# Performance work log

Measured on AMD Instinct MI355X. Metric: run time of the kernel, lower is better.

Reference implementation:

```python
import functools
import jax, jax.numpy as jnp
from jax import lax
import numpy as np

D_MODEL = 1024
BATCH = 32
SEQ = 256
DEPTH = 4
DEC_BATCH = 8
DEC_SEQ = 2048
PAST_LEN = 512

GRID_W = 64
HEAD_DIM = 64
NA_HEADS = 8
NA_WIN_R = 8
NA_WIN_C = 16
GQA_HEADS = 8
GQA_KV_HEADS = 2
BRANCH_W = 512
N_BRANCH = 4
CONV_K = 3
POOL_WINDOWS = (2, 4, 8, 16)
POOL_GROUPS = 4
POOL_GW = BRANCH_W // POOL_GROUPS
N_EXPERTS = 16
EXPERT_FF = 1024
EC_CAPACITY = 2
Q_BLOCK = 128
ROPE_THETA = 10000.0
LN_EPS = 1e-6
RMS_EPS = 1e-6
N_MOD = 6
ADA_INIT = 0.5
DEEPNORM_ALPHA = (2 * DEPTH) ** 0.25
DEEPNORM_BETA = (8 * DEPTH) ** -0.25
NA_W = NA_HEADS * HEAD_DIM
GQA_QW = GQA_HEADS * HEAD_DIM
GQA_KW = GQA_KV_HEADS * HEAD_DIM
IN_SIZES = (NA_W, NA_W, NA_W, GQA_QW, GQA_KW, GQA_KW, BRANCH_W, BRANCH_W, BRANCH_W, BRANCH_W, N_BRANCH * D_MODEL)
IN_OFFSETS = tuple(int(v) for v in np.cumsum(IN_SIZES)[:-1])
IN_W = int(sum(IN_SIZES))


def layer_norm(x, g, b):
    xf = x.astype(jnp.float32)
    mu = jnp.mean(xf, -1, keepdims=True)
    var = jnp.mean(jnp.square(xf - mu), -1, keepdims=True)
    return ((xf - mu) * lax.rsqrt(var + LN_EPS) * g + b).astype(x.dtype)


def rms_norm(x, g):
    xf = x.astype(jnp.float32)
    return (xf * lax.rsqrt(jnp.mean(xf * xf, -1, keepdims=True) + RMS_EPS) * g).astype(x.dtype)


def adaln(cvec, w, b):
    return jnp.einsum("bd,dk->bk", jax.nn.silu(cvec), w) + b


def modulate(x, shift, scale):
    return x * (1 + scale) + shift


def _rotate(xh, ang):
    x1, x2 = jnp.split(xh.astype(jnp.float32), 2, axis=-1)
    cos = jnp.cos(ang)[None, :, None, :]
    sin = jnp.sin(ang)[None, :, None, :]
    return jnp.concatenate([x1 * cos - x2 * sin, x1 * sin + x2 * cos], -1)


def axial_rope(x):
    L = x.shape[1]
    t = jnp.arange(L)
    n_freq = HEAD_DIM // 4
    inv = ROPE_THETA ** (-jnp.arange(n_freq, dtype=jnp.float32) / n_freq)
    ang_r = (t // GRID_W).astype(jnp.float32)[:, None] * inv
    ang_c = (t % GRID_W).astype(jnp.float32)[:, None] * inv
    xr, xc = jnp.split(x, 2, axis=-1)
    return jnp.concatenate([_rotate(xr, ang_r), _rotate(xc, ang_c)], -1).astype(x.dtype)


def blocked_attention(q, k, v):
    B, Lq, H, dh = q.shape
    G = k.shape[2]
    R = H // G
    scale = dh ** -0.5
    nb = Lq // Q_BLOCK
    qb = q.reshape(B, nb, Q_BLOCK, G, R, dh).transpose(1, 0, 2, 3, 4, 5)

    def one_block(qi):
        s = jnp.einsum("bqgrd,bkgd->bgrqk", qi, k, preferred_element_type=jnp.float32) * scale
        p = jax.nn.softmax(s, axis=-1).astype(v.dtype)
        return jnp.einsum("bgrqk,bkgd->bqgrd", p, v)

    o = lax.map(one_block, qb)
    return o.transpose(1, 0, 2, 3, 4, 5).reshape(B, Lq, H * dh)


def neighbourhood_attention(q, k, v, kc, vc, rpb):
    B, L, H, dh = q.shape
    rows = L // GRID_W
    wr = min(NA_WIN_R, rows)
    wc = NA_WIN_C
    scale = dh ** -0.5
    qg = q.reshape(B, rows, GRID_W, H, dh).transpose(1, 0, 2, 3, 4)
    kg = k.reshape(B, rows, GRID_W, H, dh)
    vg = v.reshape(B, rows, GRID_W, H, dh)
    cols = np.arange(GRID_W)
    col_start = np.clip(cols - wc // 2, 0, GRID_W - wc)
    col_idx = col_start[:, None] + np.arange(wc)[None, :]
    col_rel = col_idx - cols[:, None] + (NA_WIN_C - 1)
    row_starts = jnp.asarray(np.clip(np.arange(rows) - wr // 2, 0, rows - wr), jnp.int32)
    row_ids = jnp.arange(rows, dtype=jnp.int32)

    def one_row(args):
        qr, r, rs = args
        k_rows = lax.dynamic_slice_in_dim(kg, rs, wr, axis=1)
        v_rows = lax.dynamic_slice_in_dim(vg, rs, wr, axis=1)
        k_win = k_rows[:, :, col_idx]
        v_win = v_rows[:, :, col_idx]
        row_rel = rs + jnp.arange(wr) - r + (NA_WIN_R - 1)
        bias = rpb[:, row_rel[:, None, None], col_rel[None, :, :]]
        s_loc = jnp.einsum("bqhd,biqjhd->bhqij", qr, k_win, preferred_element_type=jnp.float32) * scale
        s_loc = s_loc + bias.transpose(0, 2, 1, 3)[None]
        s_ctx = jnp.einsum("bqhd,bphd->bhqp", qr, kc, preferred_element_type=jnp.float32) * scale
        s = jnp.concatenate([s_loc.reshape(B, H, GRID_W, wr * wc), s_ctx], axis=-1)
        p = jax.nn.softmax(s, axis=-1).astype(v.dtype)
        p_loc = p[..., : wr * wc].reshape(B, H, GRID_W, wr, wc)
        p_ctx = p[..., wr * wc:]
        return (jnp.einsum("bhqij,biqjhd->bqhd", p_loc, v_win)
                + jnp.einsum("bhqp,bphd->bqhd", p_ctx, vc))

    o = lax.map(one_row, (qg, row_ids, row_starts))
    return o.transpose(1, 0, 2, 3, 4).reshape(B, L, H * dh)


def short_conv(xb, xc, xh, w, b):
    u = xc * xh
    y = lax.conv_general_dilated(u, w[:, None, :], window_strides=(1,),
                                 padding=[(CONV_K // 2, CONV_K // 2)],
                                 dimension_numbers=("NWC", "WIO", "NWC"),
                                 feature_group_count=BRANCH_W) + b
    return xb * y


def multiscale_pool(u, w_grp, scale):
    B, L, _ = u.shape
    uf = u.astype(jnp.float32)
    cs = jnp.concatenate([jnp.zeros((B, 1, BRANCH_W), jnp.float32), jnp.cumsum(uf, axis=1)], axis=1)
    t = jnp.arange(L)
    outs = []
    for g, win in enumerate(POOL_WINDOWS):
        lo = jnp.clip(t - win // 2, 0, L)
        hi = jnp.clip(t + win // 2, 0, L)
        sl = slice(g * POOL_GW, (g + 1) * POOL_GW)
        csg = cs[..., sl]
        cnt = (hi - lo).astype(jnp.float32)[None, :, None]
        outs.append((csg[:, hi] - csg[:, lo]) / cnt - uf[..., sl])
    pooled = jnp.stack(outs, axis=2).astype(u.dtype)
    mixed = jnp.einsum("blgc,gcd->blgd", pooled, w_grp)
    return mixed.reshape(B, L, BRANCH_W) * scale


def merge_branches(branches, gate_logits, w_branch, w_out):
    B, L, _ = gate_logits.shape
    bstack = jnp.stack(branches, axis=2)
    proj = jnp.einsum("blnc,ncd->blnd", bstack, w_branch)
    gates = jax.nn.sigmoid(gate_logits.reshape(B, L, N_BRANCH, D_MODEL))
    merged = jnp.sum(gates * proj, axis=2)
    return jnp.einsum("bld,de->ble", merged, w_out)


def split_inputs(h, w_in):
    return jnp.split(jnp.einsum("bld,dk->blk", h, w_in), IN_OFFSETS, axis=-1)


def mixer_context(h, p):
    B, L, _ = h.shape
    (na_q, na_k, na_v, g_q, g_k, g_v, cv_b, cv_c, cv_h, pl_u, gate_logits) = split_inputs(h, p["w_in"])
    na_q = na_q.reshape(B, L, NA_HEADS, HEAD_DIM)
    na_k = na_k.reshape(B, L, NA_HEADS, HEAD_DIM)
    na_v = na_v.reshape(B, L, NA_HEADS, HEAD_DIM)
    o_na = blocked_attention(na_q, na_k, na_v)
    g_q = rms_norm(g_q.reshape(B, L, GQA_HEADS, HEAD_DIM), p["qn_g"])
    g_k = rms_norm(g_k.reshape(B, L, GQA_KV_HEADS, HEAD_DIM), p["kn_g"])
    g_v = g_v.reshape(B, L, GQA_KV_HEADS, HEAD_DIM)
    o_gqa = blocked_attention(g_q, g_k, g_v)
    o_conv = short_conv(cv_b, cv_c, cv_h, p["conv_w"], p["conv_b"])
    o_pool = multiscale_pool(pl_u, p["pool_w"], p["pool_scale"])
    y = merge_branches((o_na, o_gqa, o_conv, o_pool), gate_logits, p["w_branch"], p["w_out"])
    return y, (na_k, na_v, g_k, g_v)


def mixer_latent(h, p, na_kc, na_vc, gqa_kc, gqa_vc):
    B, L, _ = h.shape
    (na_q, na_k, na_v, g_q, g_k, g_v, cv_b, cv_c, cv_h, pl_u, gate_logits) = split_inputs(h, p["w_in"])
    o_na = neighbourhood_attention(na_q.reshape(B, L, NA_HEADS, HEAD_DIM),
                                   na_k.reshape(B, L, NA_HEADS, HEAD_DIM),
                                   na_v.reshape(B, L, NA_HEADS, HEAD_DIM),
                                   na_kc, na_vc, p["na_rpb"])
    g_q = axial_rope(rms_norm(g_q.reshape(B, L, GQA_HEADS, HEAD_DIM), p["qn_g"]))
    g_k = axial_rope(rms_norm(g_k.reshape(B, L, GQA_KV_HEADS, HEAD_DIM), p["kn_g"]))
    g_v = g_v.reshape(B, L, GQA_KV_HEADS, HEAD_DIM)
    o_gqa = blocked_attention(g_q, jnp.concatenate([g_k, gqa_kc], axis=1),
                              jnp.concatenate([g_v, gqa_vc], axis=1))
    o_conv = short_conv(cv_b, cv_c, cv_h, p["conv_w"], p["conv_b"])
    o_pool = multiscale_pool(pl_u, p["pool_w"], p["pool_scale"])
    y = merge_branches((o_na, o_gqa, o_conv, o_pool), gate_logits, p["w_branch"], p["w_out"])
    return y, None


def expert_choice_moe(x, w_router, w_gate, w_up, w_down):
    B, L, D = x.shape
    n = B * L
    cap = EC_CAPACITY * n // N_EXPERTS
    xt = x.reshape(n, D)
    aff = jax.nn.softmax(jnp.einsum("nd,de->ne", xt, w_router, preferred_element_type=jnp.float32), axis=-1)
    g, idx = lax.top_k(aff.T, cap)
    xs = xt[idx]
    hdn = jax.nn.silu(jnp.einsum("ecd,edf->ecf", xs, w_gate)) * jnp.einsum("ecd,edf->ecf", xs, w_up)
    ye = jnp.einsum("ecf,efd->ecd", hdn, w_down) * g[..., None].astype(x.dtype)
    y = jnp.zeros_like(xt).at[idx.reshape(-1)].add(ye.reshape(-1, D))
    return y.reshape(B, L, D)


def post_norm_layer(x, mod, mix_fn, p):
    shift1, scale1, gate1, shift2, scale2, gate2 = jnp.split(mod, N_MOD, axis=-1)
    y_mix, ctx = mix_fn(modulate(x, shift1, scale1))
    x = layer_norm(DEEPNORM_ALPHA * x + gate1 * y_mix, p["ln1_g"], p["ln1_b"])
    y_ff = expert_choice_moe(modulate(x, shift2, scale2), p["w_router"], p["w_gate"], p["w_up"], p["w_down"])
    x = layer_norm(DEEPNORM_ALPHA * x + gate2 * y_ff, p["ln2_g"], p["ln2_b"])
    return x, ctx


def setup_inputs(seed: int = 0) -> dict:
    key = jax.random.key(seed)
    ks = jax.random.split(key, 32)
    nrm = lambda k, s: jax.random.normal(k, s, jnp.float32)
    D = D_MODEL
    return {
        "x_prompt": nrm(ks[0], (BATCH, SEQ, D)),
        "x_sample": nrm(ks[1], (DEC_BATCH, DEC_SEQ, D)),
        "cache_na_k": nrm(ks[2], (DEC_BATCH, DEPTH, PAST_LEN, NA_HEADS, HEAD_DIM)),
        "cache_na_v": nrm(ks[3], (DEC_BATCH, DEPTH, PAST_LEN, NA_HEADS, HEAD_DIM)),
        "cache_gqa_k": nrm(ks[4], (DEC_BATCH, DEPTH, PAST_LEN, GQA_KV_HEADS, HEAD_DIM)),
        "cache_gqa_v": nrm(ks[5], (DEC_BATCH, DEPTH, PAST_LEN, GQA_KV_HEADS, HEAD_DIM)),
        "c": nrm(ks[6], (DEC_BATCH, D)),
# ... rest of the reference not shown
```

## Files before the change

kernel.hip:

```cpp
#include <hip/hip_runtime.h>
#include <cstdio>
#include <cstdint>

#ifndef MK_ONE_LAUNCH
#define MK_ONE_LAUNCH 1
#endif

#define LAS __attribute__((address_space(3)))
typedef unsigned short bf16_t;
typedef short bf16x8 __attribute__((ext_vector_type(8)));
typedef float f32x4 __attribute__((ext_vector_type(4)));
typedef float f32x16 __attribute__((ext_vector_type(16)));
typedef unsigned u32x4 __attribute__((ext_vector_type(4)));
typedef unsigned u32x2 __attribute__((ext_vector_type(2)));

constexpr int D = 1024, NCTX = 8192, NLAT = 16384, NTOK = 24576, DEPTH = 4, INW = 8448;
constexpr int C_NAQ = 0, C_NAK = 512, C_NAV = 1024, C_GQ = 1536, C_GK = 2048, C_GV = 2176, C_CVB = 2304, C_CVC = 2816, C_CVH = 3328, C_PLU = 3840, C_GATE = 4352;
constexpr int BRW = 2048;
constexpr float ALPHA = 1.6817928305074290f;
constexpr float LOG2E = 1.4426950408889634f;
constexpr float C2 = 0.125f * 1.4426950408889634f;
constexpr size_t O_X = 0, O_SNAK = (size_t)NTOK * D, O_SNAV = O_SNAK + 16777216, O_SGK = O_SNAV + 16777216, O_SGV = O_SGK + 4194304, O_END = O_SGV + 4194304;
constexpr size_t MiB = 1u << 20;
constexpr size_t WS_CTL = 0, CTL_BYTES = 1 * MiB;
// ... 199 lines not shown
#undef PG8_SA
#undef PG8_SB
#undef PG8_STAGE
#undef PG8_STAGE_B
#undef PG8_LDA
#undef PG8_LDB
#undef PG8_MMA
#undef PG8_WAIT_V
#undef PG8_WAIT_L
#undef PG8_BAR
#undef PG8_SCHED
}

struct SchedLin {
    static constexpr bool GATHER = false;
    int G, c, nM, nN, nsub; const char* A; const char* B; int lda, K; size_t asub, bsub;
    __device__ __forceinline__ size_t a_hstep() const { return (size_t)HALF * lda * 2; }
    __device__ __forceinline__ bool next(int i, GUnit& u) const {
        const int j = i / nsub, nb = i - j * nsub; const int L = j * G + c; const int nwg = nM * nN; if (L >= nwg) return false;
        const int wg = xcd_remap(L, nwg), nig = 8 * nN, gid = wg / nig, fm = gid * 8, rem = wg - gid * nig, gsz = (nM - fm) < 8 ? (nM - fm) : 8;
        u.pm = fm + rem % gsz; u.pn = rem / gsz; u.aux = nb; u.rowbase = u.pm * BM;
        u.A = A + (size_t)u.pm * BM * lda * 2 + nb * asub; u.B = B + (size_t)u.pn * BM * K * 2 + nb * bsub; return true;
    }
    __device__ __forceinline__ unsigned a_off(const GUnit&, int row, int col) const { return (unsigned)(row * lda + col) * 2u; }
};
struct SchedGU {
    static constexpr bool GATHER = true;
    int G, c; const char* H; const char* W; const int* idx;
    __device__ __forceinline__ size_t a_hstep() const { return 0; }
    __device__ __forceinline__ bool next(int i, GUnit& u) const {
        const int L = i * G + c; if (L >= 1536) return false;
        const int wg = xcd_remap(L, 1536); int e, pm, pn, lb;
        if (wg < 1024) { e = wg >> 6; const int r = wg & 63; pm = r & 7; pn = r >> 3; lb = 16384 + e * 2048; }
        else { const int w2 = wg - 1024; e = w2 >> 5; const int r = w2 & 31; pm = r & 3; pn = r >> 2; lb = e * 1024; }
        u.pm = pm; u.pn = pn; u.aux = e; u.rowbase = lb + pm * BM; u.A = H; u.B = W + ((size_t)e * 2048 + (size_t)pn * BM) * 1024; return true;
    }
    __device__ __forceinline__ unsigned a_off(const GUnit& u, int row, int col) const { return (unsigned)(idx[u.rowbase + row] * 512 + col) * 2u; }
};
struct SchedDown {
    static constexpr bool GATHER = false;
    int G, c; const char* A; const char* W;
    __device__ __forceinline__ size_t a_hstep() const { return (size_t)HALF * 1024; }
    __device__ __forceinline__ bool next(int i, GUnit& u) const {
        const int L = i * G + c; if (L >= 768) return false;
        const int wg = xcd_remap(L, 768); const int pm = wg >> 2, pn = wg & 3; const int e = pm < 64 ? (pm >> 2) : ((pm - 64) >> 3);
        u.pm = pm; u.pn = pn; u.aux = e; u.rowbase = pm * BM; u.A = A + (size_t)pm * BM * 1024; u.B = W + ((size_t)e * 1024 + (size_t)pn * BM) * 1024; return true;
    }
    __device__ __forceinline__ unsigned a_off(const GUnit&, int row, int col) const { return (unsigned)(row * 512 + col) * 2u; }
};

struct EpiWin {
    static constexpr bool PERM = true, FP8 = false; bf16_t* BIG; float* out; int layer;
    __device__ __forceinline__ bool operator()(f32x4 (&acc)[2][2][4][2], const GUnit& u, int wr, int wc, int fr, int fq) const {
        const int pm = u.pm, pn = u.pn; const bool gate = pn >= 17;
#pragma unroll
        for (int bj = 0; bj < 2; ++bj) {
            const int col = pn * BM + bj * HALF + wc * 32 + 8 * fq;
            float* sp = nullptr; int spitch = 0, scol = 0;
            if (pm < 32) {
                if (col >= C_NAK && col < C_NAV) { sp = out + O_SNAK; spitch = 512; scol = col - C_NAK; }
                else if (col >= C_NAV && col < C_GQ) { sp = out + O_SNAV; spitch = 512; scol = col - C_NAV; }
                else if (col >= C_GV && col < C_CVB) { sp = out + O_SGV; spitch = 128; scol = col - C_GV; }
            }
#pragma unroll
            for (int ai = 0; ai < 2; ++ai)
#pragma unroll
                for (int m = 0; m < 4; ++m) {
                    const int t = ai * HALF + wr * 64 + m * 16 + fr; const size_t row = (size_t)pm * BM + t;
                    f32x4 v0 = acc[ai][bj][m][0], v1 = acc[ai][bj][m][1];
                    if (gate) {
#pragma unroll
                        for (int j = 0; j < 4; ++j) { v0[j] = fmaxf(sigmoidf_(v0[j]), 1e-30f); v1[j] = fmaxf(sigmoidf_(v1[j]), 1e-30f); }
                    }
                    u32x4 w; w.x = cvt_pk_bf16(v0[0], v0[1]); w.y = cvt_pk_bf16(v0[2], v0[3]); w.z = cvt_pk_bf16(v1[0], v1[1]); w.w = cvt_pk_bf16(v1[2], v1[3]);
                    *(u32x4*)(BIG + row * INW + col) = w;
                    if (sp) { float* o = sp + ((size_t)(pm * 4 + layer) * 256 + t) * spitch + scol; *(f32x4*)o = v0; *(f32x4*)(o + 4) = v1; }
                }
        }
        return true;
    }
};
struct EpiBranch {
    static constexpr bool PERM = true, FP8 = false; const bf16_t* BIG; bf16_t* MRG;
    __device__ __forceinline__ bool operator()(f32x4 (&acc)[2][2][4][2], const GUnit& u, int wr, int wc, int fr, int fq) const {
        const int nb = u.aux; const bool last = nb == 3; const int dofs = last ? 0 : 1024;
#pragma unroll
        for (int ai = 0; ai < 2; ++ai) {
            const size_t row0 = (size_t)u.pm * BM + ai * HALF + wr * 64 + fr; const int col0 = u.pn * BM + wc * 32 + 8 * fq;
            const bf16_t* gp = BIG + row0 * INW + C_GATE + nb * 1024 + col0;
#pragma unroll
            for (int bj = 0; bj < 2; ++bj) {
                u32x4 g0[4], g1[4];
#pragma unroll
                for (int m = 0; m < 4; ++m) { g0[m] = *(const u32x4*)(gp + (size_t)m * 16 * INW + bj * HALF); g1[m] = *(const u32x4*)(gp + (size_t)m * 16 * INW + bj * HALF + dofs); }
#pragma unroll
                for (int m = 0; m < 4; ++m) {
                    const u32x4 a = g0[m], b = g1[m];
                    float s[8] = {bflo(a.x), bfhi(a.x), bflo(a.y), bfhi(a.y), bflo(a.z), bfhi(a.z), bflo(a.w), bfhi(a.w)};
                    const float d[8] = {bflo(b.x), bfhi(b.x), bflo(b.y), bfhi(b.y), bflo(b.z), bfhi(b.z), bflo(b.w), bfhi(b.w)};
#pragma unroll
                    for (int j = 0; j < 8; ++j) s[j] = last ? s[j] : s[j] * __builtin_amdgcn_rcpf(d[j]);
                    f32x4 v0 = acc[ai][bj][m][0], v1 = acc[ai][bj][m][1];
#pragma unroll
                    for (int j = 0; j < 4; ++j) { v0[j] *= s[j]; v1[j] *= s[4 + j]; }
                    acc[ai][bj][m][0] = v0; acc[ai][bj][m][1] = v1;
                    if (last) { u32x4 w; w.x = cvt_pk_bf16(v0[0], v0[1]); w.y = cvt_pk_bf16(v0[2], v0[3]); w.z = cvt_pk_bf16(v1[0], v1[1]); w.w = cvt_pk_bf16(v1[2], v1[3]);
                        *(u32x4*)(MRG + (row0 + m * 16) * D + col0 + bj * HALF) = w; }
                }
                asm volatile("" ::: "memory");
            }
        }
        return last;
    }
};
struct EpiWout {
    static constexpr bool PERM = true, FP8 = false; const bf16_t* x; const float* mod; bf16_t* V;
    __device__ __forceinline__ bool operator()(f32x4 (&acc)[2][2][4][2], const GUnit& u, int wr, int wc, int fr, int fq) const {
        const int mr = u.pm < 32 ? 0 : 1 + ((u.pm - 32) >> 3); const float* g1 = mod + mr * 6144 + 2048;
#pragma unroll
        for (int bj = 0; bj < 2; ++bj) {
            const int col = u.pn * BM + bj * HALF + wc * 32 + 8 * fq; const f32x4 gv0 = *(const f32x4*)(g1 + col), gv1 = *(const f32x4*)(g1 + col + 4);
            const size_t off0 = ((size_t)u.pm * BM + wr * 64 + fr) * D + col;
#pragma unroll
            for (int ai = 0; ai < 2; ++ai) {
                u32x4 xv[4];
#pragma unroll
                for (int m = 0; m < 4; ++m) xv[m] = *(const u32x4*)(x + off0 + (size_t)(ai * HALF + m * 16) * D);
#pragma unroll
                for (int m = 0; m < 4; ++m) { const u32x4 a = xv[m]; const f32x4 x0 = {h16lo(a.x), h16hi(a.x), h16lo(a.y), h16hi(a.y)}, x1 = {h16lo(a.z), h16hi(a.z), h16lo(a.w), h16hi(a.w)};
// ... 122 lines not shown
        if (t + 2 < NT) ATT_LOAD(t + 2, kA, vA);
        ATT_COMPUTE(t);
        if (t + 1 < NT) ATT_WRITE(1, kB, vB);
        ATT_SYNC();
        if (t + 1 >= NT) break;
        if (t + 3 < NT) ATT_LOAD(t + 3, kB, vB);
        ATT_COMPUTE(t + 1);
        if (t + 2 < NT) ATT_WRITE(0, kA, vA);
        ATT_SYNC();
    }
    const float ltot = lrun + __shfl_xor(lrun, 32), inv = 1.0f / ltot;
    bf16_t* op = u.o + (size_t)(wid * 32 + r32) * u.opitch + 4 * hh;
#pragma unroll
    for (int g = 0; g < 4; ++g) {
        u32x2 w; w.x = cvt_pk_bf16(o0[4 * g] * inv, o0[4 * g + 1] * inv); w.y = cvt_pk_bf16(o0[4 * g + 2] * inv, o0[4 * g + 3] * inv); *(u32x2*)(op + 8 * g) = w;
        u32x2 x; x.x = cvt_pk_bf16(o1[4 * g] * inv, o1[4 * g + 1] * inv); x.y = cvt_pk_bf16(o1[4 * g + 2] * inv, o1[4 * g + 3] * inv); *(u32x2*)(op + 32 + 8 * g) = x;
    }
#undef ATT_LOAD
#undef ATT_WRITE
#undef ATT_SYNC
#undef ATT_COMPUTE
}

template <int VAR> __device__ __forceinline__ void ph_attention(const Args& a, int l, LAS unsigned char* lds, int G, int bx) {
    const bf16_t* BIG = (const bf16_t*)(a.ws + WS_BIG); bf16_t* BR = VAR ? (bf16_t*)(a.ws + WS_H) : (bf16_t*)(a.ws + WS_BR); const int BRW_ = VAR ? 1024 : BRW;
    for (int i = 0;; ++i) {
        const int au = i * G + bx; if (au >= 1536) break;
        AUnit u; u.k1 = nullptr; u.v1 = nullptr; u.pitch1 = 0; u.nt1 = 0; u.na = 0; u.qrow0 = 0; u.krow0 = 0; u.rpb = nullptr; u.pitch0 = INW;
        if (au < 512) {
            const int b = au >> 6, h = (au >> 3) & 7, qb = au & 7; const size_t rq = (size_t)NCTX + b * 2048 + qb * 256, rk = (size_t)NCTX + b * 2048;
            u.q = BIG + rq * INW + C_GQ + h * 64; u.o = BR + rq * BRW_ + 512 + h * 64;
            u.k0 = BIG + rk * INW + C_GK + (h >> 2) * 64; u.v0 = BIG + rk * INW + C_GV + (h >> 2) * 64; u.nt0 = 32;
            const size_t co = (size_t)((b * 4 + l) * 512) * 128 + (h >> 2) * 64;
            u.k1 = (const bf16_t*)(a.ws + WS_CGK) + co; u.v1 = (const bf16_t*)(a.ws + WS_CGV) + co; u.pitch1 = 128; u.nt1 = 8;
        } else if (au < 1024) {
            const int a2 = au - 512, b = a2 >> 6, h = (a2 >> 3) & 7, rq4 = a2 & 7; const size_t rq = (size_t)NCTX + b * 2048 + rq4 * 256;
            u.q = BIG + rq * INW + C_NAQ + h * 64; u.o = BR + rq * BRW_ + h * 64;
            u.qrow0 = 4 * rq4; u.krow0 = min(max(4 * rq4 - 4, 0), 24); const int kend = min(max(4 * rq4 - 1, 0), 24) + 8; u.nt0 = kend - u.krow0;
            const size_t rk = (size_t)NCTX + b * 2048 + u.krow0 * 64;
            u.k0 = BIG + rk * INW + C_NAK + h * 64; u.v0 = BIG + rk * INW + C_NAV + h * 64;
            const size_t co = (size_t)((b * 4 + l) * 512) * 512 + h * 64;
            u.k1 = (const bf16_t*)(a.ws + WS_CNAK) + co; u.v1 = (const bf16_t*)(a.ws + WS_CNAV) + co; u.pitch1 = 512; u.nt1 = 8;
            u.na = 1; u.rpb = a.in[I_RPB] + (size_t)(l * 8 + h) * 465;
        } else {
            const int a3 = au - 1024, kind = a3 >> 8, b = (a3 & 255) >> 3, h = a3 & 7; const size_t rq = (size_t)b * 256;
            if (kind == 0) { u.q = BIG + rq * INW + C_NAQ + h * 64; u.k0 = BIG + rq * INW + C_NAK + h * 64; u.v0 = BIG + rq * INW + C_NAV + h * 64; u.o = BR + rq * BRW_ + h * 64; }
            else { u.q = BIG + rq * INW + C_GQ + h * 64; u.k0 = BIG + rq * INW + C_GK + (h >> 2) * 64; u.v0 = BIG + rq * INW + C_GV + (h >> 2) * 64; u.o = BR + rq * BRW_ + 512 + h * 64; }
            u.nt0 = 4;
        }
        u.opitch = BRW_; if (u.na) attn_unit<VAR, true>(lds, u); else attn_unit<VAR, false>(lds, u);
    }
}

__device__ __forceinline__ void transpose_item(const float* W, int K, int N, void* WT, int mode, LAS float* scr, int item, int lane, bool fp8 = false) {
    const int nblk = N >> 5, kb = item / nblk, nb = item - kb * nblk, k0 = kb << 6, n0 = nb << 5;
#pragma unroll 8
    for (int i = 0; i < 32; ++i) { const int kk = 2 * i + (lane >> 5); scr[kk * 33 + (lane & 31)] = W[(size_t)(k0 + kk) * N + n0 + (lane & 31)]; }
    LDS_WAIT();
    const int c = lane & 7;
#pragma unroll
    for (int j = 0; j < 4; ++j) { const int n = (lane >> 3) + 8 * j, nn = n0 + n; const int orow = mode == 0 ? nn : (((nn >> 7) << 8) + (nn & 127) + (mode == 2 ? 128 : 0));
        const LAS float* s = scr + (8 * c) * 33 + n;
        if (fp8) { u32x2 o; o.x = cvt4_fp8(s[0 * 33] * W8_SCALE, s[1 * 33] * W8_SCALE, s[2 * 33] * W8_SCALE, s[3 * 33] * W8_SCALE); o.y = cvt4_fp8(s[4 * 33] * W8_SCALE, s[5 * 33] * W8_SCALE, s[6 * 33] * W8_SCALE, s[7 * 33] * W8_SCALE);
            *(u32x2*)((unsigned char*)WT + (size_t)orow * K + k0 + 8 * c) = o; }
        else { u32x4 o; o.x = cvt_pk_bf16(s[0 * 33], s[1 * 33]); o.y = cvt_pk_bf16(s[2 * 33], s[3 * 33]); o.z = cvt_pk_bf16(s[4 * 33], s[5 * 33]); o.w = cvt_pk_bf16(s[6 * 33], s[7 * 33]);
            *(u32x4*)((bf16_t*)WT + (size_t)orow * K + k0 + 8 * c) = o; } }
    LDS_WAIT();
}
constexpr int NI_WIN = 16 * 264, NI_BR = 3 * 256, NI_WO = 512, NI_E = 16 * 512, LAYER_ITEMS = NI_WIN + NI_BR + NI_WO + 3 * NI_E;
constexpr int NT_ITEMS = DEPTH * LAYER_ITEMS, NF_ITEMS = 1024, NC_ITEMS = 40960, P0_ITEMS = NT_ITEMS + NF_ITEMS + NC_ITEMS;

__device__ __forceinline__ void ph_prologue(const Args& a, LAS unsigned char* lds, int G, int bx, int tid, int wave, int lane) {
    { const int gt = bx * 512 + tid;
      if (gt < 1024) { const int pos = gt >> 4, f = gt & 15; const double invd = exp10(-(double)f * 0.25);
          const float ang = (float)pos * (float)invd; const double x = (double)ang;
          const double k = rint(x * 0.15915494309189535); const double r = fma(-k, 6.283185307179586, x) - k * 2.4492935982947064e-16;
          const double r2 = r * r; double ts = r, ss = r, tc = 1.0, sc = 1.0;
          for (int q = 1; q <= 14; ++q) { ts *= -r2 / (double)((2 * q) * (2 * q + 1)); ss += ts; tc *= -r2 / (double)((2 * q - 1) * (2 * q)); sc += tc; }
          float* rt = (float*)(a.ws + WS_ROPE); rt[2 * gt] = (float)sc; rt[2 * gt + 1] = (float)ss; } }
    if (bx < 384) {
        LAS float* sil = (LAS float*)lds; LAS float* part = (LAS float*)(lds + 36864);
        for (int i = tid; i < 9 * 1024; i += 512) { const int r = i >> 10, d = i & 1023; const float cv = r == 0 ? a.in[I_CCTX][d] : a.in[I_C][(r - 1) * 1024 + d]; sil[i] = cv * sigmoidf_(cv); }
        __syncthreads();
        for (int it = bx; it < 384; it += G) { const int l = it / 96, cg = it - l * 96;
            float acc[9];
#pragma unroll
            for (int r = 0; r < 9; ++r) acc[r] = 0.f;
            const float* wp = a.in[I_WADA] + ((size_t)l * 1024 + wave * 128) * 6144 + cg * 64 + lane;
#pragma unroll 8
            for (int d = 0; d < 128; ++d) { const float wv = wp[(size_t)d * 6144];
#pragma unroll
                for (int r = 0; r < 9; ++r) acc[r] += sil[r * 1024 + wave * 128 + d] * wv; }
#pragma unroll
            for (int r = 0; r < 9; ++r) part[(wave * 9 + r) * 64 + lane] = acc[r];
            __syncthreads();
            for (int i = tid; i < 576; i += 512) { const int r = i >> 6, col = i & 63; float s = a.in[I_BADA][l * 6144 + cg * 64 + col];
#pragma unroll
                for (int w = 0; w < 8; ++w) s += part[(w * 9 + r) * 64 + col];
                ((float*)(a.ws + WS_MOD))[(size_t)(l * 9 + r) * 6144 + cg * 64 + col] = s; }
            __syncthreads();
        }
    }
    __syncthreads();
    LAS float* scr = (LAS float*)(lds + wave * 16384);
    const int gw = bx * 8 + wave, NGW = G * 8;
    for (int it = gw; it < P0_ITEMS; it += NGW) {
        if (it < NT_ITEMS) {
            const int l = it / LAYER_ITEMS; int r = it - l * LAYER_ITEMS;
            if (r < NI_WIN) { transpose_item(a.in[I_WIN] + (size_t)l * 1024 * INW, 1024, INW, (bf16_t*)(a.ws + WS_WI) + (size_t)l * INW * 1024, 0, scr, r, lane); continue; } r -= NI_WIN;
            if (r < NI_BR) { const int n = r >> 8; transpose_item(a.in[I_WBR] + (size_t)(l * 4 + n) * 512 * 1024, 512, 1024, (bf16_t*)(a.ws + WS_WBR) + (size_t)(l * 4 + n) * 1024 * 512, 0, scr, r & 255, lane); continue; } r -= NI_BR;
            if (r < NI_WO) { transpose_item(a.in[I_WOUT] + (size_t)l * 1024 * 1024, 1024, 1024, (bf16_t*)(a.ws + WS_WO) + (size_t)l * 1024 * 1024, 0, scr, r, lane); continue; } r -= NI_WO;
            const int which = r / NI_E; r -= which * NI_E; const int e = r >> 9; r &= 511; const size_t le = (size_t)(l * 16 + e);
            if (which == 0) transpose_item(a.in[I_WG] + le * 1048576, 1024, 1024, a.ws + WS_WGU8 + le * 2097152, 1, scr, r, lane, true);
            else if (which == 1) transpose_item(a.in[I_WU] + le * 1048576, 1024, 1024, a.ws + WS_WGU8 + le * 2097152, 2, scr, r, lane, true);
            else transpose_item(a.in[I_WDN] + le * 1048576, 1024, 1024, a.ws + WS_WD8 + le * 1048576, 0, scr, r, lane, true);
        } else if (it < NT_ITEMS + NF_ITEMS) {
            const int r = it - NT_ITEMS, l = r >> 8, g = (r >> 6) & 3, cb = (r >> 4) & 3, db = r & 15, c0 = cb * 32, d0 = db * 64;
            const float* pw = a.in[I_POOLW] + ((size_t)(l * 4 + g) * 128 + c0) * 128;
#pragma unroll 8
            for (int q = 0; q < 64; ++q) scr[lane + 64 * q] = pw[lane + 64 * q];
            LDS_WAIT();
            float acc[32];
#pragma unroll
            for (int ci = 0; ci < 32; ++ci) acc[ci] = 0.f;
            const float* wb = a.in[I_WBR] + ((size_t)(l * 4 + 3) * 512 + g * 128) * 1024 + d0 + lane; const float* ps = a.in[I_POOLS] + l * 512 + g * 128;
            for (int j = 0; j < 128; ++j) { const float wv = wb[(size_t)j * 1024] * ps[j];
#pragma unroll
                for (int ci = 0; ci < 32; ++ci) acc[ci] += scr[ci * 128 + j] * wv; }
            bf16_t* o = (bf16_t*)(a.ws + WS_WBR) + ((size_t)(l * 4 + 3) * 1024 + d0 + lane) * 512 + g * 128 + c0;
#pragma unroll
            for (int q = 0; q < 4; ++q) { u32x4 w; w.x = cvt_pk_bf16(acc[8 * q], acc[8 * q + 1]); w.y = cvt_pk_bf16(acc[8 * q + 2], acc[8 * q + 3]); w.z = cvt_pk_bf16(acc[8 * q + 4], acc[8 * q + 5]); w.w = cvt_pk_bf16(acc[8 * q + 6], acc[8 * q + 7]);
                *(u32x4*)(o + 8 * q) = w; }
            LDS_WAIT();
        } else {
            int r = it - NT_ITEMS - NF_ITEMS; const float* src; bf16_t* dst;
            if (r < 16384) { src = a.in[I_CNAK]; dst = (bf16_t*)(a.ws + WS_CNAK); }
            else if (r < 32768) { r -= 16384; src = a.in[I_CNAV]; dst = (bf16_t*)(a.ws + WS_CNAV); }
            else if (r < 36864) { r -= 32768; src = a.in[I_CGK]; dst = (bf16_t*)(a.ws + WS_CGK); }
            else { r -= 36864; src = a.in[I_CGV]; dst = (bf16_t*)(a.ws + WS_CGV); }
            const size_t e0 = (size_t)r * 512 + lane * 8; const f32x4 x0 = *(const f32x4*)(src + e0), x1 = *(const f32x4*)(src + e0 + 4);
            u32x4 w; w.x = cvt_pk_bf16(x0[0], x0[1]); w.y = cvt_pk_bf16(x0[2], x0[3]); w.z = cvt_pk_bf16(x1[0], x1[1]); w.w = cvt_pk_bf16(x1[2], x1[3]);
            *(u32x4*)(dst + e0) = w;
        }
    }
}

__device__ __forceinline__ float sum16(float v) { v += __shfl_xor(v, 1); v += __shfl_xor(v, 2); v += __shfl_xor(v, 4); v += __shfl_xor(v, 8); return v; }
__device__ __forceinline__ float sum32(float v) { v = sum16(v); v += __shfl_xor(v, 16); return v; }
__device__ __forceinline__ void ph_x(const Args& a, int l, int gw, int NGW, int lane) {
    const float* mod = (const float*)(a.ws + WS_MOD); bf16_t* H = (bf16_t*)(a.ws + WS_H);
    const int* slot = (const int*)(a.ws + WS_SLOT); const float* aff = (const float*)(a.ws + WS_AFF); const bf16_t* YE = (const bf16_t*)(a.ws + WS_YE);
    const int s = lane & 31, r = lane >> 5;
    for (int t0 = gw * 2; t0 < NTOK; t0 += NGW * 2) {
        const int tok = t0 + r, mr = modrow_of_tok(tok); float* xo = a.out + (size_t)tok * D + 8 * s; bf16_t* xb = (bf16_t*)(a.ws + WS_XB) + (size_t)tok * D + 8 * s; f32x4 x[8];
        if (l == 0) { const float* xi = (tok < NCTX ? a.in[I_XP] + (size_t)tok * D : a.in[I_XS] + (size_t)(tok - NCTX) * D) + 8 * s;
#pragma unroll
            for (int c = 0; c < 4; ++c) { x[2 * c] = *(const f32x4*)(xi + 256 * c); x[2 * c + 1] = *(const f32x4*)(xi + 256 * c + 4); }
        } else {
#pragma unroll
            for (int c = 0; c < 4; ++c) { const u32x4 w = *(const u32x4*)(xb + 256 * c); x[2 * c] = (f32x4){h16lo(w.x), h16hi(w.x), h16lo(w.y), h16hi(w.y)}; x[2 * c + 1] = (f32x4){h16lo(w.z), h16hi(w.z), h16lo(w.w), h16hi(w.w)}; }
            f32x4 acc[8];
#pragma unroll
            for (int j = 0; j < 8; ++j) acc[j] = (f32x4){0.f, 0.f, 0.f, 0.f};
            int sl = -1; float af = 0.f; if (s < 16) { sl = slot[tok * 16 + s]; af = aff[tok * 16 + s]; }
            unsigned m = (unsigned)(__ballot(sl >= 0) >> (32 * r)) & 0xffffu;
            const int ebase = tok < NCTX ? 0 : 16384, ecap = tok < NCTX ? 1024 : 2048;
            while (__any(m != 0u)) {
                const bool valid = m != 0u; const int e = valid ? __builtin_ctz(m) : 0; m &= m - 1u;
                const int si = __shfl(sl, (lane & 32) + e); const float g = valid ? __shfl(af, (lane & 32) + e) : 0.f;
                const bf16_t* yr = YE + (size_t)(ebase + e * ecap + (valid ? si : 0)) * D + 8 * s;
#pragma unroll
                for (int c = 0; c < 4; ++c) { const u32x4 w = *(const u32x4*)(yr + 256 * c);
                    acc[2 * c][0] += g * bflo(w.x); acc[2 * c][1] += g * bfhi(w.x); acc[2 * c][2] += g * bflo(w.y); acc[2 * c][3] += g * bfhi(w.y);
                    acc[2 * c + 1][0] += g * bflo(w.z); acc[2 * c + 1][1] += g * bfhi(w.z); acc[2 * c + 1][2] += g * bflo(w.w); acc[2 * c + 1][3] += g * bfhi(w.w); }
            }
            const float* mp = mod + (size_t)((l - 1) * 9 + mr) * 6144 + 5 * 1024 + 8 * s; float s1 = 0.f;
#pragma unroll
            for (int c = 0; c < 4; ++c)
#pragma unroll
                for (int h = 0; h < 2; ++h) { const int j = 2 * c + h; const f32x4 g2 = *(const f32x4*)(mp + 256 * c + 4 * h); x[j] = ALPHA * x[j] + g2 * acc[j]; s1 += (x[j][0] + x[j][1]) + (x[j][2] + x[j][3]); }
            const float mean = sum32(s1) * (1.f / D); float s2 = 0.f;
#pragma unroll
            for (int j = 0; j < 8; ++j) { x[j] = x[j] - mean; s2 += (x[j][0] * x[j][0] + x[j][1] * x[j][1]) + (x[j][2] * x[j][2] + x[j][3] * x[j][3]); }
            const float rstd = 1.0f / sqrtf(sum32(s2) * (1.f / D) + 1e-6f);
            const float* gp = a.in[I_LN2G] + (l - 1) * 1024 + 8 * s; const float* bp = a.in[I_LN2B] + (l - 1) * 1024 + 8 * s;
#pragma unroll
            for (int c = 0; c < 4; ++c)
#pragma unroll
                for (int h = 0; h < 2; ++h) { const int j = 2 * c + h; x[j] = x[j] * rstd * *(const f32x4*)(gp + 256 * c + 4 * h) + *(const f32x4*)(bp + 256 * c + 4 * h); }
        }
        if (l == DEPTH) {
#pragma unroll
            for (int c = 0; c < 4; ++c) { *(f32x4*)(xo + 256 * c) = x[2 * c]; *(f32x4*)(xo + 256 * c + 4) = x[2 * c + 1]; } }
        else {
#pragma unroll
            for (int c = 0; c < 4; ++c) { u32x4 w; w.x = cvt_pk_f16(x[2 * c][0], x[2 * c][1]); w.y = cvt_pk_f16(x[2 * c][2], x[2 * c][3]); w.z = cvt_pk_f16(x[2 * c + 1][0], x[2 * c + 1][1]); w.w = cvt_pk_f16(x[2 * c + 1][2], x[2 * c + 1][3]); *(u32x4*)(xb + 256 * c) = w; } }
        if (l < DEPTH) { const float* mp = mod + (size_t)(l * 9 + mr) * 6144 + 8 * s; bf16_t* ho = H + (size_t)tok * D + 8 * s;
#pragma unroll
            for (int c = 0; c < 4; ++c) { f32x4 h0, h1;
                { const f32x4 sh = *(const f32x4*)(mp + 256 * c), sc = *(const f32x4*)(mp + 1024 + 256 * c); h0 = x[2 * c] * (1.0f + sc) + sh; }
                { const f32x4 sh = *(const f32x4*)(mp + 256 * c + 4), sc = *(const f32x4*)(mp + 1024 + 256 * c + 4); h1 = x[2 * c + 1] * (1.0f + sc) + sh; }
                u32x4 w; w.x = cvt_pk_bf16(h0[0], h0[1]); w.y = cvt_pk_bf16(h0[2], h0[3]); w.z = cvt_pk_bf16(h1[0], h1[1]); w.w = cvt_pk_bf16(h1[2], h1[3]); *(u32x4*)(ho + 256 * c) = w; } }
    }
}

__device__ __forceinline__ void ph_thin(const Args& a, int l, int gw, int NGW, int lane) {
    bf16_t* BIG = (bf16_t*)(a.ws + WS_BIG); bf16_t* BR = (bf16_t*)(a.ws + WS_BR); const float* rope = (const float*)(a.ws + WS_ROPE);
    const int sub = lane & 7, quarter = sub >> 1, c0 = 8 * lane;
    for (int q = gw; q < NTOK / 4; q += NGW) {
        const int tok0 = 4 * q; const bool lat = tok0 >= NCTX; const int t0 = lat ? ((tok0 - NCTX) & 2047) : (tok0 & 255), L = lat ? 2048 : 256;
        bf16_t* row0 = BIG + (size_t)tok0 * INW;
#pragma unroll
        for (int pass = 0; pass < 2; ++pass) {
            if (pass == 1 && lane >= 16) break;
            const float* gp = (pass == 0 ? a.in[I_QNG] : a.in[I_KNG]) + l * 64 + 8 * sub; float gw8[8];
#pragma unroll
            for (int i = 0; i < 8; ++i) gw8[i] = gp[i];
            u32x4 w[4];
#pragma unroll
            for (int k = 0; k < 4; ++k) w[k] = *(const u32x4*)(row0 + (size_t)k * INW + (pass == 0 ? C_GQ : C_GK) + 8 * lane);
#pragma unroll
            for (int k = 0; k < 4; ++k) { const int t = t0 + k; const int pos = quarter < 2 ? (t >> 6) : (t & 63);
                float x[8] = {bflo(w[k].x), bfhi(w[k].x), bflo(w[k].y), bfhi(w[k].y), bflo(w[k].z), bfhi(w[k].z), bflo(w[k].w), bfhi(w[k].w)};
                float ss = 0.f;
#pragma unroll
                for (int i = 0; i < 8; ++i) ss += x[i] * x[i];
                ss += __shfl_xor(ss, 1); ss += __shfl_xor(ss, 2); ss += __shfl_xor(ss, 4);
                const float rn = 1.0f / sqrtf(ss * (1.f / 64.f) + 1e-6f);
#pragma unroll
                for (int i = 0; i < 8; ++i) x[i] = x[i] * rn * gw8[i];
                if (lat) { const float* rp = rope + (pos * 16 + (sub & 1) * 8) * 2;
#pragma unroll
                    for (int i = 0; i < 8; ++i) { const float pr = __shfl_xor(x[i], 2); const float cs = rp[2 * i], sn = rp[2 * i + 1];
                        x[i] = (quarter & 1) ? (pr * sn + x[i] * cs) : (x[i] * cs - pr * sn); } }
                u32x4 o; o.x = cvt_pk_bf16(x[0], x[1]); o.y = cvt_pk_bf16(x[2], x[3]); o.z = cvt_pk_bf16(x[4], x[5]); o.w = cvt_pk_bf16(x[6], x[7]);
                *(u32x4*)(row0 + (size_t)k * INW + (pass == 0 ? C_GQ : C_GK) + 8 * lane) = o;
                if (pass == 1 && !lat) { float* so = a.out + O_SGK + ((size_t)((tok0 >> 8) * 4 + l) * 256 + t) * 128 + 8 * lane; *(f32x4*)so = (f32x4){x[0], x[1], x[2], x[3]}; *(f32x4*)(so + 4) = (f32x4){x[4], x[5], x[6], x[7]}; } }
        }
        { float u[6][8];
#pragma unroll
          for (int rr = 0; rr < 6; ++rr) { const int tt = t0 - 1 + rr;
              if (tt >= 0 && tt < L) { const bf16_t* p = row0 + (ptrdiff_t)(rr - 1) * INW; const u32x4 cw = *(const u32x4*)(p + C_CVC + c0), hw = *(const u32x4*)(p + C_CVH + c0);
                  u[rr][0] = bflo(cw.x) * bflo(hw.x); u[rr][1] = bfhi(cw.x) * bfhi(hw.x); u[rr][2] = bflo(cw.y) * bflo(hw.y); u[rr][3] = bfhi(cw.y) * bfhi(hw.y);
                  u[rr][4] = bflo(cw.z) * bflo(hw.z); u[rr][5] = bfhi(cw.z) * bfhi(hw.z); u[rr][6] = bflo(cw.w) * bflo(hw.w); u[rr][7] = bfhi(cw.w) * bfhi(hw.w); }
              else {
#pragma unroll
                  for (int i = 0; i < 8; ++i) u[rr][i] = 0.f; } }
          const float* cb = a.in[I_CONVB] + l * 512 + c0; const float* wk = a.in[I_CONVW] + (size_t)l * 3 * 512 + c0; float w0[8], w1[8], w2[8], bb[8];
#pragma unroll
          for (int i = 0; i < 8; ++i) { w0[i] = wk[i]; w1[i] = wk[512 + i]; w2[i] = wk[1024 + i]; bb[i] = cb[i]; }
#pragma unroll
          for (int k = 0; k < 4; ++k) { const u32x4 bw = *(const u32x4*)(row0 + (size_t)k * INW + C_CVB + c0); float y[8];
#pragma unroll
              for (int i = 0; i < 8; ++i) y[i] = bb[i] + w0[i] * u[k][i] + w1[i] * u[k + 1][i] + w2[i] * u[k + 2][i];
              u32x4 o; o.x = cvt_pk_bf16(bflo(bw.x) * y[0], bfhi(bw.x) * y[1]); o.y = cvt_pk_bf16(bflo(bw.y) * y[2], bfhi(bw.y) * y[3]); o.z = cvt_pk_bf16(bflo(bw.z) * y[4], bfhi(bw.z) * y[5]); o.w = cvt_pk_bf16(bflo(bw.w) * y[6], bfhi(bw.w) * y[7]);
// ... 102 lines not shown
            __syncthreads();
            prefix = bc[0]; krem = (int)bc[1]; mask |= 255u << shift;
            __syncthreads();
        }
        const unsigned T = prefix; const int C = n >> 9, i0 = tid * C; int ceq = 0;
        for (int i = 0; i < C; ++i) ceq += (keys[i0 + i] == T) ? 1 : 0;
        int tot; int er = block_excl_scan(ceq, sc, tid, tot); int csel = 0; { int e2 = er;
            for (int i = 0; i < C; ++i) { const unsigned k = keys[i0 + i]; const bool sel = k > T || (k == T && e2 < krem); e2 += (k == T) ? 1 : 0; csel += sel ? 1 : 0; } }
        int so = block_excl_scan(csel, sc, tid, tot);
        for (int i = 0; i < C; ++i) { const unsigned k = keys[i0 + i]; const bool sel = k > T || (k == T && er < krem); er += (k == T) ? 1 : 0;
            const int tok = tbase + i0 + i; slot[tok * 16 + e] = sel ? so : -1; if (sel) { idx[lbase + so] = tok; ++so; } }
        __syncthreads();
    }
}

__device__ __forceinline__ Args load_args() {
#if defined(__HIP_DEVICE_COMPILE__)
    const __attribute__((address_space(4))) unsigned char* p = (const __attribute__((address_space(4))) unsigned char*)__builtin_amdgcn_kernarg_segment_ptr(); asm volatile("" : "+s"(p));
    return *(const __attribute__((address_space(4))) Args*)p;
#else
    return Args{};
#endif
}
#define PH_VIEW() const Args a = load_args(); const int tid = opaque_v((int)threadIdx.x), lane = tid & 63, wave = __builtin_amdgcn_readfirstlane(tid >> 6); \
    const int G = opaque_s((int)gridDim.x), bx = opaque_s((int)blockIdx.x), gw = bx * 8 + wave, NGW = G * 8; LAS unsigned char* lds = (LAS unsigned char*)smem; (void)lane; (void)wave; (void)gw; (void)NGW; (void)lds; (void)tid
constexpr int N_PHASES = 2 + 10 * DEPTH;
#ifndef PH_MASK
#define PH_MASK 0xFFFF
#endif
#define PHON(j) (((PH_MASK) >> (j)) & 1)
#ifndef ATT_SHADOW
#define ATT_SHADOW 0
#endif
#ifndef REP_MASK
#define REP_MASK 0
#endif
#define NREP(j) (1 + (((REP_MASK) >> (j)) & 1))
__global__ void __launch_bounds__(512, 2) mk_fwd(Args a_) {
    extern __shared__ __attribute__((aligned(16))) unsigned char smem[];
    { volatile LAS unsigned* MISC = (volatile LAS unsigned*)((LAS unsigned char*)smem + MISC_OFF);
      if (threadIdx.x < 32) MISC[threadIdx.x] = 0u;
      __syncthreads();
      (void)xcd_barrier_post((unsigned*)(a_.ws + WS_CTL) + CW_BAR, MISC + 8); }
    const int lo = a_.ph_lo, hi = a_.ph_hi;
#define IN(k) (lo <= (k) && (k) < hi)
#define SEAM(k) do { if (IN(k) && IN((k) + 1)) { const Args sa = load_args(); XcdBarrier b; b.bar = (unsigned*)(sa.ws + WS_CTL) + CW_BAR; b.x = xb_xcc_id(); b.st = (volatile LAS unsigned*)((LAS unsigned char*)smem + MISC_OFF) + 8; xcd_barrier(b); } } while (0)
#define SEAMF() do { const Args sa = load_args(); XcdBarrier b; b.bar = (unsigned*)(sa.ws + WS_CTL) + CW_BAR; b.x = xb_xcc_id(); b.st = (volatile LAS unsigned*)((LAS unsigned char*)smem + MISC_OFF) + 8; xcd_barrier(b); } while (0)
    if (PHON(10) && IN(0)) for (int rep_ = 0; rep_ < NREP(10); ++rep_) { if (rep_) { SEAMF(); } { PH_VIEW(); ph_prologue(a, lds, G, bx, tid, wave, lane); } }
    SEAM(0);
    for (int l = 0; l < DEPTH; ++l) {
        const int pb = 1 + 10 * l;
        if (PHON(0) && IN(pb + 0)) { PH_VIEW(); ph_x(a, l, gw, NGW, lane); }
        SEAM(pb + 0);
        if (PHON(1) && IN(pb + 1)) for (int rep_ = 0; rep_ < NREP(1); ++rep_) { if (rep_) { SEAMF(); } { PH_VIEW(); pg8::SchedLin S{G, bx, 96, 33, 1, (const char*)(a.ws + WS_H), (const char*)(a.ws + WS_WI) + (size_t)l * INW * 1024 * 2, 1024, 1024, 0, 0};
            pg8::EpiWin E{(bf16_t*)(a.ws + WS_BIG), a.out, l}; pg8::gemm_phase(lds, 1024, S, E); } }
        SEAM(pb + 1);
        if (PHON(2) && IN(pb + 2)) { PH_VIEW(); ph_thin(a, l, gw, NGW, lane); }
        SEAM(pb + 2);
        if (PHON(3) && IN(pb + 3)) for (int rep_ = 0; rep_ < NREP(3); ++rep_) { if (rep_) { SEAMF(); } { PH_VIEW(); ph_attention<0>(a, l, lds, G, bx); if (ATT_SHADOW) ph_attention<ATT_SHADOW>(a, l, lds, G, bx); } }
        SEAM(pb + 3);
        if (PHON(4) && IN(pb + 4)) for (int rep_ = 0; rep_ < NREP(4); ++rep_) { if (rep_) { SEAMF(); } { PH_VIEW(); pg8::SchedLin S{G, bx, 96, 4, 4, (const char*)(a.ws + WS_BR), (const char*)(a.ws + WS_WBR) + (size_t)l * 4 * 1024 * 512 * 2, BRW, 512, 512 * 2, (size_t)1024 * 512 * 2};
            pg8::EpiBranch E{(const bf16_t*)(a.ws + WS_BIG), (bf16_t*)(a.ws + WS_MRG)}; pg8::gemm_phase(lds, 512, S, E); } }
        SEAM(pb + 4);
        if (PHON(5) && IN(pb + 5)) for (int rep_ = 0; rep_ < NREP(5); ++rep_) { if (rep_) { SEAMF(); } { PH_VIEW(); pg8::SchedLin S{G, bx, 96, 4, 1, (const char*)(a.ws + WS_MRG), (const char*)(a.ws + WS_WO) + (size_t)l * 1024 * 1024 * 2, 1024, 1024, 0, 0};
            pg8::EpiWout E{(const bf16_t*)(a.ws + WS_XB), (const float*)(a.ws + WS_MOD) + (size_t)l * 9 * 6144, (bf16_t*)(a.ws + WS_V)}; pg8::gemm_phase(lds, 1024, S, E); } }
        SEAM(pb + 5);
        if (PHON(6) && IN(pb + 6)) for (int rep_ = 0; rep_ < NREP(6); ++rep_) { if (rep_) { SEAMF(); } { PH_VIEW(); ph_ln1(a, l, lds, tid, gw, NGW, lane); } }
        SEAM(pb + 6);
        if (PHON(7) && IN(pb + 7)) for (int rep_ = 0; rep_ < NREP(7); ++rep_) { if (rep_) { SEAMF(); } { PH_VIEW(); ph_topk(a, lds, G, bx, tid); } }
        SEAM(pb + 7);
        if (PHON(8) && IN(pb + 8)) for (int rep_ = 0; rep_ < NREP(8); ++rep_) { if (rep_) { SEAMF(); } { PH_VIEW(); pg8::SchedGU S{G, bx, (const char*)(a.ws + WS_H8), (const char*)(a.ws + WS_WGU8) + (size_t)l * 16 * 2048 * 1024, (const int*)(a.ws + WS_IDX)};
            pg8::EpiGU E{a.ws + WS_HDN}; pg8::gemm_phase(lds, 512, S, E); } }
        SEAM(pb + 8);
        if (PHON(9) && IN(pb + 9)) for (int rep_ = 0; rep_ < NREP(9); ++rep_) { if (rep_) { SEAMF(); } { PH_VIEW(); pg8::SchedDown S{G, bx, (const char*)(a.ws + WS_HDN), (const char*)(a.ws + WS_WD8) + (size_t)l * 16 * 1024 * 1024};
            pg8::EpiDown E{(bf16_t*)(a.ws + WS_YE)}; pg8::gemm_phase(lds, 512, S, E); } }
        SEAM(pb + 9);
    }
    if (PHON(0) && IN(N_PHASES - 1)) { PH_VIEW(); ph_x(a, DEPTH, gw, NGW, lane); }
#undef IN
#undef SEAM
}

extern "C" void kernel_launch(void* const* d_in, const int* in_sizes, int n_in, void* d_out, int out_size, void* d_ws, size_t ws_size, hipStream_t stream) {
    static int grid = 0;
    if (grid == 0) {
        if (n_in != 28 || (size_t)out_size != O_END || ws_size < WS_END) { fprintf(stderr, "kernel_launch: unexpected problem (n_in %d, out %d, ws %zu); nothing launched\n", n_in, out_size, ws_size); grid = -1; return; }
        int dev = 0, cus = 0, per_cu = 0;
        if (hipGetDevice(&dev) != hipSuccess || hipDeviceGetAttribute(&cus, hipDeviceAttributeMultiprocessorCount, dev) != hipSuccess) { grid = -1; return; }
        if (hipFuncSetAttribute((const void*)mk_fwd, hipFuncAttributeMaxDynamicSharedMemorySize, LDS_BYTES) != hipSuccess) { fprintf(stderr, "kernel_launch: hipFuncSetAttribute failed\n"); grid = -1; return; }
        if (hipOccupancyMaxActiveBlocksPerMultiprocessor(&per_cu, (const void*)mk_fwd, 512, LDS_BYTES) != hipSuccess || per_cu < 1) { fprintf(stderr, "kernel_launch: occupancy query reports %d blocks per CU\n", per_cu); }
        (void)hipGetLastError();
        grid = cus;
    }
    if (grid < 0) return;
    (void)hipMemsetAsync((char*)d_ws + WS_CTL, 0, CTL_BYTES, stream);
    Args a{};
    for (int i = 0; i < 28; ++i) a.in[i] = (const float*)d_in[i];
    a.out = (float*)d_out; a.ws = (unsigned char*)d_ws;
#if MK_ONE_LAUNCH
    a.ph_lo = 0; a.ph_hi = N_PHASES;
    hipLaunchKernelGGL(mk_fwd, dim3(grid), dim3(512), LDS_BYTES, stream, a);
#else
    for (int p = 0; p < N_PHASES; ++p) { a.ph_lo = p; a.ph_hi = p + 1; hipLaunchKernelGGL(mk_fwd, dim3(grid), dim3(512), LDS_BYTES, stream, a); }
#endif
}
```

Baseline: 5.922 ms.

## Compute sigmoid gate columns of input projection in FP8 GEMM

Splits the combined input projection into a bf16 GEMM for the first 17 column tiles and a separate FP8 GEMM for the 4096 gate columns, with its own sigmoid epilogue. The prologue transposes the gate weights into an FP8 buffer, and the per-layer modulation step now also writes an FP8 copy of the modulated activations. The aim is to raise matmul throughput and halve operand bandwidth on roughly half of the input projection. In exchange it adds an extra activation write, a second GEMM phase pass, and lower precision on the gate values.

```diff
diff --git a/kernel.hip b/kernel.hip
--- a/kernel.hip
+++ b/kernel.hip
@@ -275,7 +275,7 @@
 struct EpiWin {
     static constexpr bool PERM = true, FP8 = false; bf16_t* BIG; float* out; int layer;
     __device__ __forceinline__ bool operator()(f32x4 (&acc)[2][2][4][2], const GUnit& u, int wr, int wc, int fr, int fq) const {
-        const int pm = u.pm, pn = u.pn; const bool gate = pn >= 17;
+        const int pm = u.pm, pn = u.pn;
 #pragma unroll
         for (int bj = 0; bj < 2; ++bj) {
             const int col = pn * BM + bj * HALF + wc * 32 + 8 * fq;
@@ -290,14 +290,31 @@
 #pragma unroll
                 for (int m = 0; m < 4; ++m) {
                     const int t = ai * HALF + wr * 64 + m * 16 + fr; const size_t row = (size_t)pm * BM + t;
-                    f32x4 v0 = acc[ai][bj][m][0], v1 = acc[ai][bj][m][1];
-                    if (gate) {
-#pragma unroll
-                        for (int j = 0; j < 4; ++j) { v0[j] = fmaxf(sigmoidf_(v0[j]), 1e-30f); v1[j] = fmaxf(sigmoidf_(v1[j]), 1e-30f); }
-                    }
+                    const f32x4 v0 = acc[ai][bj][m][0], v1 = acc[ai][bj][m][1];
                     u32x4 w; w.x = cvt_pk_bf16(v0[0], v0[1]); w.y = cvt_pk_bf16(v0[2], v0[3]); w.z = cvt_pk_bf16(v1[0], v1[1]); w.w = cvt_pk_bf16(v1[2], v1[3]);
                     *(u32x4*)(BIG + row * INW + col) = w;
                     if (sp) { float* o = sp + ((size_t)(pm * 4 + layer) * 256 + t) * spitch + scol; *(f32x4*)o = v0; *(f32x4*)(o + 4) = v1; }
+                }
+        }
+        return true;
+    }
+};
+struct EpiWinGate {
+    static constexpr bool PERM = true, FP8 = true; bf16_t* BIG;
+    __device__ __forceinline__ bool operator()(f32x4 (&acc)[2][2][4][2], const GUnit& u, int wr, int wc, int fr, int fq) const {
+#pragma unroll
+        for (int bj = 0; bj < 2; ++bj) {
+            const int col = C_GATE + u.pn * BM + bj * HALF + wc * 32 + 8 * fq;
+#pragma unroll
+            for (int ai = 0; ai < 2; ++ai)
+#pragma unroll
+                for (int m = 0; m < 4; ++m) {
+                    const size_t row = (size_t)u.pm * BM + ai * HALF + wr * 64 + m * 16 + fr;
+                    f32x4 v0 = acc[ai][bj][m][0], v1 = acc[ai][bj][m][1];
+#pragma unroll
+                    for (int j = 0; j < 4; ++j) { v0[j] = fmaxf(sigmoidf_(v0[j]), 1e-30f); v1[j] = fmaxf(sigmoidf_(v1[j]), 1e-30f); }
+                    u32x4 w; w.x = cvt_pk_bf16(v0[0], v0[1]); w.y = cvt_pk_bf16(v0[2], v0[3]); w.z = cvt_pk_bf16(v1[0], v1[1]); w.w = cvt_pk_bf16(v1[2], v1[3]);
+                    *(u32x4*)(BIG + row * INW + col) = w;
                 }
         }
         return true;
@@ -526,8 +543,8 @@
     }
 }
 
-__device__ __forceinline__ void transpose_item(const float* W, int K, int N, void* WT, int mode, LAS float* scr, int item, int lane, bool fp8 = false) {
-    const int nblk = N >> 5, kb = item / nblk, nb = item - kb * nblk, k0 = kb << 6, n0 = nb << 5;
+__device__ __forceinline__ void transpose_item(const float* W, int K, int N, void* WT, int mode, LAS float* scr, int item, int lane, bool fp8 = false, int ncols = 0) {
+    const int nblk = (ncols ? ncols : N) >> 5, kb = item / nblk, nb = item - kb * nblk, k0 = kb << 6, n0 = nb << 5;
 #pragma unroll 8
     for (int i = 0; i < 32; ++i) { const int kk = 2 * i + (lane >> 5); scr[kk * 33 + (lane & 31)] = W[(size_t)(k0 + kk) * N + n0 + (lane & 31)]; }
     LDS_WAIT();
@@ -541,7 +558,7 @@
             *(u32x4*)((bf16_t*)WT + (size_t)orow * K + k0 + 8 * c) = o; } }
     LDS_WAIT();
 }
-constexpr int NI_WIN = 16 * 264, NI_BR = 3 * 256, NI_WO = 512, NI_E = 16 * 512, LAYER_ITEMS = NI_WIN + NI_BR + NI_WO + 3 * NI_E;
+constexpr int NI_WINB = 16 * 136, NI_WIN8 = 16 * 128, NI_WIN = NI_WINB + NI_WIN8, NI_BR = 3 * 256, NI_WO = 512, NI_E = 16 * 512, LAYER_ITEMS = NI_WIN + NI_BR + NI_WO + 3 * NI_E;
 constexpr int NT_ITEMS = DEPTH * LAYER_ITEMS, NF_ITEMS = 1024, NC_ITEMS = 40960, P0_ITEMS = NT_ITEMS + NF_ITEMS + NC_ITEMS;
 
 __device__ __forceinline__ void ph_prologue(const Args& a, LAS unsigned char* lds, int G, int bx, int tid, int wave, int lane) {
@@ -581,7 +598,8 @@
     for (int it = gw; it < P0_ITEMS; it += NGW) {
         if (it < NT_ITEMS) {
             const int l = it / LAYER_ITEMS; int r = it - l * LAYER_ITEMS;
-            if (r < NI_WIN) { transpose_item(a.in[I_WIN] + (size_t)l * 1024 * INW, 1024, INW, (bf16_t*)(a.ws + WS_WI) + (size_t)l * INW * 1024, 0, scr, r, lane); continue; } r -= NI_WIN;
+            if (r < NI_WINB) { transpose_item(a.in[I_WIN] + (size_t)l * 1024 * INW, 1024, INW, (bf16_t*)(a.ws + WS_WI) + (size_t)l * INW * 1024, 0, scr, r, lane, false, C_GATE); continue; } r -= NI_WINB;
+            if (r < NI_WIN8) { transpose_item(a.in[I_WIN] + (size_t)l * 1024 * INW + C_GATE, 1024, INW, a.ws + WS_WI8 + (size_t)l * 4096 * 1024, 0, scr, r, lane, true, 4096); continue; } r -= NI_WIN8;
             if (r < NI_BR) { const int n = r >> 8; transpose_item(a.in[I_WBR] + (size_t)(l * 4 + n) * 512 * 1024, 512, 1024, (bf16_t*)(a.ws + WS_WBR) + (size_t)(l * 4 + n) * 1024 * 512, 0, scr, r & 255, lane); continue; } r -= NI_BR;
             if (r < NI_WO) { transpose_item(a.in[I_WOUT] + (size_t)l * 1024 * 1024, 1024, 1024, (bf16_t*)(a.ws + WS_WO) + (size_t)l * 1024 * 1024, 0, scr, r, lane); continue; } r -= NI_WO;
             const int which = r / NI_E; r -= which * NI_E; const int e = r >> 9; r &= 511; const size_t le = (size_t)(l * 16 + e);
@@ -669,12 +687,13 @@
         else {
 #pragma unroll
             for (int c = 0; c < 4; ++c) { u32x4 w; w.x = cvt_pk_f16(x[2 * c][0], x[2 * c][1]); w.y = cvt_pk_f16(x[2 * c][2], x[2 * c][3]); w.z = cvt_pk_f16(x[2 * c + 1][0], x[2 * c + 1][1]); w.w = cvt_pk_f16(x[2 * c + 1][2], x[2 * c + 1][3]); *(u32x4*)(xb + 256 * c) = w; } }
-        if (l < DEPTH) { const float* mp = mod + (size_t)(l * 9 + mr) * 6144 + 8 * s; bf16_t* ho = H + (size_t)tok * D + 8 * s;
+        if (l < DEPTH) { const float* mp = mod + (size_t)(l * 9 + mr) * 6144 + 8 * s; bf16_t* ho = H + (size_t)tok * D + 8 * s; unsigned char* ho8 = a.ws + WS_H8 + (size_t)tok * D + 8 * s;
 #pragma unroll
             for (int c = 0; c < 4; ++c) { f32x4 h0, h1;
                 { const f32x4 sh = *(const f32x4*)(mp + 256 * c), sc = *(const f32x4*)(mp + 1024 + 256 * c); h0 = x[2 * c] * (1.0f + sc) + sh; }
                 { const f32x4 sh = *(const f32x4*)(mp + 256 * c + 4), sc = *(const f32x4*)(mp + 1024 + 256 * c + 4); h1 = x[2 * c + 1] * (1.0f + sc) + sh; }
-                u32x4 w; w.x = cvt_pk_bf16(h0[0], h0[1]); w.y = cvt_pk_bf16(h0[2], h0[3]); w.z = cvt_pk_bf16(h1[0], h1[1]); w.w = cvt_pk_bf16(h1[2], h1[3]); *(u32x4*)(ho + 256 * c) = w; } }
+                u32x4 w; w.x = cvt_pk_bf16(h0[0], h0[1]); w.y = cvt_pk_bf16(h0[2], h0[3]); w.z = cvt_pk_bf16(h1[0], h1[1]); w.w = cvt_pk_bf16(h1[2], h1[3]); *(u32x4*)(ho + 256 * c) = w;
+                u32x2 w8; w8.x = cvt4_fp8(h0[0], h0[1], h0[2], h0[3]); w8.y = cvt4_fp8(h1[0], h1[1], h1[2], h1[3]); *(u32x2*)(ho8 + 256 * c) = w8; } }
     }
 }
 
@@ -883,8 +902,10 @@
         const int pb = 1 + 10 * l;
         if (PHON(0) && IN(pb + 0)) { PH_VIEW(); ph_x(a, l, gw, NGW, lane); }
         SEAM(pb + 0);
-        if (PHON(1) && IN(pb + 1)) for (int rep_ = 0; rep_ < NREP(1); ++rep_) { if (rep_) { SEAMF(); } { PH_VIEW(); pg8::SchedLin S{G, bx, 96, 33, 1, (const char*)(a.ws + WS_H), (const char*)(a.ws + WS_WI) + (size_t)l * INW * 1024 * 2, 1024, 1024, 0, 0};
-            pg8::EpiWin E{(bf16_t*)(a.ws + WS_BIG), a.out, l}; pg8::gemm_phase(lds, 1024, S, E); } }
+        if (PHON(1) && IN(pb + 1)) for (int rep_ = 0; rep_ < NREP(1); ++rep_) { if (rep_) { SEAMF(); } { PH_VIEW(); { pg8::SchedLin S{G, bx, 96, 17, 1, (const char*)(a.ws + WS_H), (const char*)(a.ws + WS_WI) + (size_t)l * INW * 1024 * 2, 1024, 1024, 0, 0};
+              pg8::EpiWin E{(bf16_t*)(a.ws + WS_BIG), a.out, l}; pg8::gemm_phase(lds, 1024, S, E); }
+            { pg8::SchedLin S{G, bx, 96, 16, 1, (const char*)(a.ws + WS_H8), (const char*)(a.ws + WS_WI8) + (size_t)l * 4096 * 1024, 512, 512, 0, 0};
+              pg8::EpiWinGate E{(bf16_t*)(a.ws + WS_BIG)}; pg8::gemm_phase(lds, 512, S, E); } } }
         SEAM(pb + 1);
         if (PHON(2) && IN(pb + 2)) { PH_VIEW(); ph_thin(a, l, gw, NGW, lane); }
         SEAM(pb + 2);
```

New measurement: 5.596 ms. 5.5% less time.
